# Kernel tuning notes

Measured on AMD Instinct MI355X. Metric: run time of the kernel, lower is better.

## Reference

```python
"""One inference step (DEPTH layers, here 1) of a hybrid decoder with parallel head groups.

Each layer: RMSNorm -> ONE combined input projection whose columns are split into
  [RG-LRU x-branch (D_REC) | RG-LRU gelu gate branch (D_REC) | q (D_ATTN) | k (N_KV*HD) | v (N_KV*HD)].
RG-LRU group: width-4 causal depthwise conv -> real-gated LRU (per-token lax.scan) -> * gelu(gate).
Attention group: sliding-window (self + 128 previous tokens) GQA with learned per-head sinks, NoPE, banded 128-blocks.
Each group output gets its own RMSNorm, groups are concatenated (width D_MODEL) -> ONE output projection,
residual add; then RMSNorm -> SwiGLU FFN -> residual add. Final RMSNorm.

Inputs:
  x_prompt (BATCH, SEQ, D_MODEL), x_sample (DEC_BATCH, DEC_SEQ, D_MODEL)
  cache_k_win, cache_v_win (DEPTH, DEC_BATCH, min(WINDOW, PAST_LEN), N_KV_HEADS, HEAD_DIM):
      K/V rows of positions PAST_LEN-W .. PAST_LEN-1 in chronological order
  state_conv (DEPTH, DEC_BATCH, CONV_W-1, D_REC): last 3 pre-conv RG-LRU branch inputs
  state_h (DEPTH, DEC_BATCH, D_REC): RG-LRU hidden state after position PAST_LEN-1
  followed by the layer weights (leading DEPTH axis) and final_norm_g (D_MODEL,).
Returns the tuple
  (y_prompt (BATCH, SEQ, D_MODEL), y_sample (DEC_BATCH, DEC_SEQ, D_MODEL),
   prompt_k_win, prompt_v_win (DEPTH, BATCH, min(WINDOW, SEQ), N_KV_HEADS, HEAD_DIM),
   prompt_conv (DEPTH, BATCH, CONV_W-1, D_REC), prompt_h (DEPTH, BATCH, D_REC),
   sample_k_win, sample_v_win (DEPTH, DEC_BATCH, min(WINDOW, PAST_LEN), N_KV_HEADS, HEAD_DIM),
   sample_conv (DEPTH, DEC_BATCH, CONV_W-1, D_REC), sample_h (DEPTH, DEC_BATCH, D_REC)).
"""
import jax, jax.numpy as jnp
from jax import lax

D_MODEL = 1024
BATCH = 8
SEQ = 2048
DEPTH = 1
DEC_BATCH = 128
DEC_SEQ = 1
PAST_LEN = 8192

D_MIX = D_MODEL
D_REC = D_MIX // 2
N_REC_BLOCKS = 8
REC_BLOCK = D_REC // N_REC_BLOCKS
CONV_W = 4
LRU_C = 8.0
N_HEADS = 8
HEAD_DIM = 64
N_KV_HEADS = 2
GQA_GROUP = N_HEADS // N_KV_HEADS
D_ATTN = N_HEADS * HEAD_DIM
D_KV = N_KV_HEADS * HEAD_DIM
WINDOW = 128
ATTN_BLOCK = 128
D_FF = -(-8 * D_MODEL // (3 * 256)) * 256
D_IN = 2 * D_REC + D_ATTN + 2 * D_KV
IN_SPLITS = (D_REC, 2 * D_REC, 2 * D_REC + D_ATTN, 2 * D_REC + D_ATTN + D_KV)
EPS = 1e-6


def _rmsnorm(x, g):
    xf = x.astype(jnp.float32)
    y = xf * lax.rsqrt(jnp.mean(xf * xf, axis=-1, keepdims=True) + EPS) * g.astype(jnp.float32)
    return y.astype(x.dtype)


def _causal_conv(x, buf, w, b):
    xp = jnp.concatenate([buf.astype(x.dtype), x], axis=1)
    T = x.shape[1]
    y = b + xp[:, 0:T] * w[0]
    for j in range(1, CONV_W):
        y = y + xp[:, j:j + T] * w[j]
    return y, xp[:, xp.shape[1] - (CONV_W - 1):]


def _block_diag(x, w, b):
    xb = x.reshape(x.shape[:-1] + (N_REC_BLOCKS, REC_BLOCK))
    y = jnp.einsum('btni,nij->btnj', xb, w.astype(jnp.float32))
    return y.reshape(x.shape) + b.astype(jnp.float32)


def _rglru(x, h0, gate_a_w, gate_a_b, gate_x_w, gate_x_b, lru_lambda):
    xf = x.astype(jnp.float32)
    r = jax.nn.sigmoid(_block_diag(xf, gate_a_w, gate_a_b))
    i = jax.nn.sigmoid(_block_diag(xf, gate_x_w, gate_x_b))
    log_a = -LRU_C * r * jax.nn.softplus(-lru_lambda.astype(jnp.float32))
    a = jnp.exp(log_a)
    u = jnp.sqrt(-jnp.expm1(2.0 * log_a)) * (i * xf)

    def step(h, au):
        a_t, u_t = au
        h = a_t * h + u_t
        return h, h

    h_last, hs = lax.scan(step, h0.astype(jnp.float32),
                          (jnp.swapaxes(a, 0, 1), jnp.swapaxes(u, 0, 1)))
    return jnp.swapaxes(hs, 0, 1), h_last


def _sink_attention(q, k, v, mask, sinks):
    s = jnp.einsum('bnqkgd,bnskd->bnkgqs', q.astype(jnp.float32), k.astype(jnp.float32)) * (HEAD_DIM ** -0.5)
    s = jnp.where(mask[None, :, None, None], s, -jnp.inf)
    sink = sinks.astype(jnp.float32).reshape(1, 1, N_KV_HEADS, GQA_GROUP, 1, 1)
    sink = jnp.broadcast_to(sink, s.shape[:-1] + (1,))
    p = jax.nn.softmax(jnp.concatenate([s, sink], axis=-1), axis=-1)[..., :-1]
    o = jnp.einsum('bnkgqs,bnskd->bnqkgd', p, v.astype(jnp.float32))
    return o.astype(q.dtype)


def _prompt_attention(q, k, v, sinks):
    B, T = q.shape[:2]
    nb = T // ATTN_BLOCK
    qb = q.reshape(B, nb, ATTN_BLOCK, N_KV_HEADS, GQA_GROUP, HEAD_DIM)
    kb = k.reshape(B, nb, ATTN_BLOCK, N_KV_HEADS, HEAD_DIM)
    vb = v.reshape(B, nb, ATTN_BLOCK, N_KV_HEADS, HEAD_DIM)

    def band(xb):
        prev = jnp.concatenate([jnp.zeros_like(xb[:, :1]), xb[:, :-1]], axis=1)
        return jnp.concatenate([prev, xb], axis=2)

    blk = jnp.arange(nb)[:, None, None] * ATTN_BLOCK
    qpos = blk + jnp.arange(ATTN_BLOCK)[None, :, None]
    kpos = blk - ATTN_BLOCK + jnp.arange(2 * ATTN_BLOCK)[None, None, :]
    mask = (kpos >= 0) & (kpos <= qpos) & (kpos >= qpos - WINDOW)
    o = _sink_attention(qb, band(kb), band(vb), mask, sinks)
    return o.reshape(B, T, D_ATTN)


def _sample_attention(q, k, v, k_buf, v_buf, sinks):
    B, T = q.shape[:2]
    Wb = k_buf.shape[1]
    k_all = jnp.concatenate([k_buf.astype(k.dtype), k], axis=1)
    v_all = jnp.concatenate([v_buf.astype(v.dtype), v], axis=1)
    qpos = Wb + jnp.arange(T)[:, None]
    kpos = jnp.arange(Wb + T)[None, :]
    mask = ((kpos <= qpos) & (kpos >= qpos - WINDOW))[None]
    o = _sink_attention(q[:, None], k_all[:, None], v_all[:, None], mask, sinks)
    return o.reshape(B, T, D_ATTN), k_all[:, T:], v_all[:, T:]


def _layer(x, conv_buf, h0, k_buf, v_buf, norm1_g, w_in, conv_w, conv_b, gate_a_w, gate_a_b,
           gate_x_w, gate_x_b, lru_lambda, attn_sinks, rec_norm_g, attn_norm_g, w_out,
           norm2_g, w_gate, w_up, w_down):
    B, T, _ = x.shape
    xn = _rmsnorm(x, norm1_g)
    z = jnp.einsum('btd,de->bte', xn, w_in)
    xr, gr, q, k, v = jnp.split(z, IN_SPLITS, axis=-1)
    if conv_buf is None:
        conv_buf = jnp.zeros((B, CONV_W - 1, D_REC), x.dtype)
        h0 = jnp.zeros((B, D_REC), jnp.float32)
    xc, new_conv = _causal_conv(xr, conv_buf, conv_w, conv_b)
    hs, h_last = _rglru(xc, h0, gate_a_w, gate_a_b, gate_x_w, gate_x_b, lru_lambda)
    rec = (hs * jax.nn.gelu(gr.astype(jnp.float32))).astype(x.dtype)
    q = q.reshape(B, T, N_KV_HEADS, GQA_GROUP, HEAD_DIM)
    k = k.reshape(B, T, N_KV_HEADS, HEAD_DIM)
    v = v.reshape(B, T, N_KV_HEADS, HEAD_DIM)
    if k_buf is None:
        att = _prompt_attention(q, k, v, attn_sinks)
        keep = min(WINDOW, T)
        new_k, new_v = k[:, T - keep:], v[:, T - keep:]
    else:
        att, new_k, new_v = _sample_attention(q, k, v, k_buf, v_buf, attn_sinks)
    mix = jnp.concatenate([_rmsnorm(rec, rec_norm_g), _rmsnorm(att, attn_norm_g)], axis=-1)
    h = x + jnp.einsum('bte,ed->btd', mix, w_out)
    hn = _rmsnorm(h, norm2_g)
    ff = jax.nn.silu(jnp.einsum('btd,df->btf', hn, w_gate)) * jnp.einsum('btd,df->btf', hn, w_up)
    y = h + jnp.einsum('btf,fd->btd', ff, w_down)
    return y, new_k, new_v, new_conv, h_last.astype(x.dtype)


def setup_inputs(seed: int = 0) -> dict:
    key = jax.random.key(seed)
    ks = jax.random.split(key, 24)
    f32 = jnp.float32
    w_buf = min(WINDOW, PAST_LEN)

    def nrm(k, shape, scale):
        return jax.random.normal(k, shape, f32) * scale

    def gain(k, shape):
        return 1.0 + 0.05 * jax.random.normal(k, shape, f32)

    a0 = jax.random.uniform(ks[14], (DEPTH, D_REC), f32, 0.9, 0.999)
    s = a0 ** (1.0 / LRU_C)
    lru_lambda = jnp.log(s) - jnp.log1p(-s)
    return {
        'x_prompt': nrm(ks[0], (BATCH, SEQ, D_MODEL), 1.0),
        'x_sample': nrm(ks[1], (DEC_BATCH, DEC_SEQ, D_MODEL), 1.0),
        'cache_k_win': nrm(ks[2], (DEPTH, DEC_BATCH, w_buf, N_KV_HEADS, HEAD_DIM), 1.0),
        'cache_v_win': nrm(ks[3], (DEPTH, DEC_BATCH, w_buf, N_KV_HEADS, HEAD_DIM), 1.0),
        'state_conv': nrm(ks[4], (DEPTH, DEC_BATCH, CONV_W - 1, D_REC), 1.0),
        'state_h': nrm(ks[5], (DEPTH, DEC_BATCH, D_REC), 0.5),
        'norm1_g': gain(ks[6], (DEPTH, D_MODEL)),
        'w_in': nrm(ks[7], (DEPTH, D_MODEL, D_IN), D_MODEL ** -0.5),
        'conv_w': nrm(ks[8], (DEPTH, CONV_W, D_REC), CONV_W ** -0.5),
        'conv_b': nrm(ks[9], (DEPTH, D_REC), 0.02),
        'gate_a_w': nrm(ks[10], (DEPTH, N_REC_BLOCKS, REC_BLOCK, REC_BLOCK), REC_BLOCK ** -0.5),
        'gate_a_b': nrm(ks[11], (DEPTH, D_REC), 0.02),
        'gate_x_w': nrm(ks[12], (DEPTH, N_REC_BLOCKS, REC_BLOCK, REC_BLOCK), REC_BLOCK ** -0.5),
        'gate_x_b': nrm(ks[13], (DEPTH, D_REC), 0.02),
        'lru_lambda': lru_lambda,
        'attn_sinks': nrm(ks[15], (DEPTH, N_HEADS), 0.5),
        'rec_norm_g': gain(ks[16], (DEPTH, D_REC)),
        'attn_norm_g': gain(ks[17], (DEPTH, D_ATTN)),
        'w_out': nrm(ks[18], (DEPTH, D_MIX, D_MODEL), D_MIX ** -0.5),
        'norm2_g': gain(ks[19], (DEPTH, D_MODEL)),
        'w_gate': nrm(ks[20], (DEPTH, D_MODEL, D_FF), D_MODEL ** -0.5),
        'w_up': nrm(ks[21], (DEPTH, D_MODEL, D_FF), D_MODEL ** -0.5),
        'w_down': nrm(ks[22], (DEPTH, D_FF, D_MODEL), D_FF ** -0.5),
        'final_norm_g': gain(ks[23], (D_MODEL,)),
    }


def reference(x_prompt, x_sample, cache_k_win, cache_v_win, state_conv, state_h,
              norm1_g, w_in, conv_w, conv_b, gate_a_w, gate_a_b, gate_x_w, gate_x_b,
              lru_lambda, attn_sinks, rec_norm_g, attn_norm_g, w_out, norm2_g,
              w_gate, w_up, w_down, final_norm_g):
    params = (norm1_g, w_in, conv_w, conv_b, gate_a_w, gate_a_b, gate_x_w, gate_x_b,
              lru_lambda, attn_sinks, rec_norm_g, attn_norm_g, w_out, norm2_g,
              w_gate, w_up, w_down)
    yp, ys = x_prompt, x_sample
    pk, pv, pc, ph = [], [], [], []
    sk, sv, sc, sh = [], [], [], []
    for l in range(DEPTH):
        p = [t[l] for t in params]
        yp, k1, v1, c1, h1 = _layer(yp, None, None, None, None, *p)
        ys, k2, v2, c2, h2 = _layer(ys, state_conv[l], state_h[l], cache_k_win[l], cache_v_win[l], *p)
        pk.append(k1); pv.append(v1); pc.append(c1); ph.append(h1)
        sk.append(k2); sv.append(v2); sc.append(c2); sh.append(h2)
    y_prompt = _rmsnorm(yp, final_norm_g)
    y_sample = _rmsnorm(ys, final_norm_g)
    return (y_prompt, y_sample, jnp.stack(pk), jnp.stack(pv), jnp.stack(pc), jnp.stack(ph),
            jnp.stack(sk), jnp.stack(sv), jnp.stack(sc), jnp.stack(sh))
```

## Files before the change

kernel.hip:

```cpp
#include <hip/hip_runtime.h>
#include <hip/hip_cooperative_groups.h>
#include <cstdio>
#include <cstdint>
namespace cg = cooperative_groups;
namespace pg8 {
#define PG8_LAS __attribute__((address_space(3)))
typedef unsigned short bf16_t;
typedef short bf16x8 __attribute__((ext_vector_type(8)));
typedef float f32x4 __attribute__((ext_vector_type(4)));
typedef unsigned u32x4 __attribute__((ext_vector_type(4)));
constexpr int BM = 256, BK = 64, HALF = 128, HTB = HALF * BK * 2  , STAGE_BYTES = 8 * HTB, NXCD = 8, WGM = 8;

__host__ __device__ __forceinline__ int lds_byte(int r, int c) { const int st = (r >> 4) * 2 + (c >> 5), rr = r & 15, cc = c & 31, ob = rr * 64 + cc * 2; return st * 1024 + (ob ^ (((ob >> 9) & 1) << 5)); }
__host__ __device__ __forceinline__ void stage_rc(int b, int& R, int& C) { const int st = b / 1024, sb = b % 1024, swz = sb ^ (((sb >> 9) & 1) << 5); R = (st >> 1) * 16 + swz / 64; C = (st & 1) * 32 + (swz % 64) / 2; }
__host__ __device__ __forceinline__ int perm32(int rho) { const int n = rho >> 4, i = rho & 15; return 8 * (i >> 2) + 4 * n + (i & 3); }

struct Unit { int pm, pn; };
struct Gemm { const bf16_t* A; const bf16_t* Bt; int M, N, K; };

struct StaticOrder {
    int nM, nN, nwg, G, c;
    __host__ __device__ void init(int M, int N, int G_, int c_) { nM = M / BM; nN = N / BM; nwg = nM * nN; G = G_; c = c_; }
    __host__ __device__ bool next(int i, Unit& u) const {
        const long L = (long)i * G + c; if (L >= nwg) return false;
        int wgid = (int)L; { const int q = nwg / NXCD, r = nwg % NXCD, xcd = wgid % NXCD, off = wgid / NXCD; wgid = (xcd < r ? xcd * (q + 1) : r * (q + 1) + (xcd - r) * q) + off; }
        const int nig = WGM * nN, gid = wgid / nig, fm = gid * WGM, gsz = (nM - fm) < WGM ? (nM - fm) : WGM;
        u.pm = fm + ((wgid % nig) % gsz); u.pn = (wgid % nig) / gsz; return true;
    }
    __device__ __forceinline__ void a_ready(const Unit&) const {}
    __device__ __forceinline__ void done(const Unit&) const {}
};

template <class Epi, class Sched, bool ALIGN_EPI = false, bool SP2 = false>
__device__ __forceinline__ void gemm_phase(PG8_LAS unsigned char* lds, const Gemm g, const Sched& S, const Epi& E) {
    int tid_ = threadIdx.x; asm volatile("" : "+v"(tid_));
    const int tid = tid_, wid = __builtin_amdgcn_readfirstlane(tid >> 6), lane = tid & 63, wr = wid >> 2, wc = wid & 3, fr = lane & 15, fq = lane >> 4;
    const int K = g.K, nt = K / BK;
    unsigned voffA[2], voffB[2];
#pragma unroll
    for (int i = 0; i < 2; ++i) { int R, C; stage_rc(tid * 16 + i * 8192, R, C); const int Rb = Epi::PERM ? ((R & ~31) + perm32(R & 31)) : R;
        voffA[i] = (unsigned)(R * K + C) * 2u; voffB[i] = (unsigned)(Rb * K + C) * 2u; }
    const size_t kstep = (size_t)(BK * 2);
    const size_t hstep = (size_t)HALF * K * 2;
    const size_t tstep = 2 * hstep;
    const unsigned ldsw = (unsigned)wid * 1024u;
    const int aoff = lds_byte(wr * 64 + fr, fq * 8), boff = lds_byte(wc * 32 + fr, fq * 8);
#define PG8_SA(b, h) (((b) * 2 + (h)) * HTB)
#define PG8_SB(b, h) ((4 + (b) * 2 + (h)) * HTB)
#define PG8_STAGE(bufoff, gbase, voff) do { _Pragma("unroll") for (int _i = 0; _i < 2; ++_i) \
        __builtin_amdgcn_global_load_lds((const unsigned*)((const char*)(gbase) + (voff)[_i]), (PG8_LAS unsigned*)(lds + (bufoff) + ldsw + _i * 8192), 16, 0, 0); } while (0)
#define PG8_LDA(dst, b, h) do { _Pragma("unroll") for (int m = 0; m < 4; ++m) _Pragma("unroll") for (int k = 0; k < 2; ++k) dst[m][k] = *(const PG8_LAS bf16x8*)(lds + PG8_SA(b, h) + aoff + m * 2048 + k * 1024); } while (0)
#define PG8_LDB(dst, b, h) do { _Pragma("unroll") for (int n = 0; n < 2; ++n) _Pragma("unroll") for (int k = 0; k < 2; ++k) dst[n][k] = *(const PG8_LAS bf16x8*)(lds + PG8_SB(b, h) + boff + n * 2048 + k * 1024); } while (0)
#define PG8_MMA(ai, bj, At, Bt) do { __builtin_amdgcn_s_setprio(1); _Pragma("unroll") for (int m = 0; m < 4; ++m) _Pragma("unroll") for (int n = 0; n < 2; ++n) _Pragma("unroll") for (int k = 0; k < 2; ++k) \
        acc[ai][bj][m][n] = __builtin_amdgcn_mfma_f32_16x16x32_bf16(Bt[n][k], At[m][k], acc[ai][bj][m][n], 0, 0, 0); __builtin_amdgcn_s_setprio(0); } while (0)
#define PG8_WAIT_V(n) asm volatile("s_waitcnt vmcnt(" #n ")" ::: "memory")
#define PG8_WAIT_L(n) asm volatile("s_waitcnt lgkmcnt(" #n ")" ::: "memory")
#define PG8_BAR __builtin_amdgcn_s_barrier()
#define PG8_SCHED __builtin_amdgcn_sched_barrier(0)
    Unit cur, nxt; int ui = 0;
    if (!S.next(0, cur)) return;
    f32x4 acc[2][2][4][2];
#pragma unroll
    for (int a = 0; a < 2; ++a)
#pragma unroll
        for (int b = 0; b < 2; ++b)
#pragma unroll
            for (int m = 0; m < 4; ++m)
#pragma unroll
                for (int n = 0; n < 2; ++n) acc[a][b][m][n] = (f32x4){0.f, 0.f, 0.f, 0.f};
    bf16x8 At[4][2], B0[2][2], B1[2][2];
    const char* cA = (const char*)g.A + (size_t)cur.pm * tstep; const char* cB = (const char*)g.Bt + (size_t)cur.pn * tstep;
    S.a_ready(cur);
    if constexpr (SP2) {
        PG8_STAGE(PG8_SB(0, 0), cB, voffB); PG8_STAGE(PG8_SB(0, 1), cB + hstep, voffB); PG8_STAGE(PG8_SA(0, 0), cA, voffA); PG8_STAGE(PG8_SA(0, 1), cA + hstep, voffA);
        if (wr == 1) PG8_BAR;
        PG8_WAIT_V(2); PG8_BAR;
        PG8_STAGE(PG8_SB(1, 0), cB + kstep, voffB); PG8_STAGE(PG8_SA(1, 0), cA + kstep, voffA); PG8_STAGE(PG8_SB(1, 1), cB + hstep + kstep, voffB);
        PG8_WAIT_V(6); PG8_BAR;
    } else {
        PG8_STAGE(PG8_SB(0, 0), cB, voffB); PG8_STAGE(PG8_SA(0, 0), cA, voffA); PG8_STAGE(PG8_SB(0, 1), cB + hstep, voffB); PG8_STAGE(PG8_SA(0, 1), cA + hstep, voffA);
        if (wr == 1) PG8_BAR;
        PG8_WAIT_V(4); PG8_BAR;
        PG8_STAGE(PG8_SB(1, 0), cB + kstep, voffB); PG8_STAGE(PG8_SA(1, 0), cA + kstep, voffA); PG8_STAGE(PG8_SB(1, 1), cB + hstep + kstep, voffB);
        PG8_WAIT_V(6); PG8_BAR;
    }
    for (;;) {
        const bool has_next = S.next(ui + 1, nxt);
        const char* nA = has_next ? (const char*)g.A + (size_t)nxt.pm * tstep : cA; const char* nB = has_next ? (const char*)g.Bt + (size_t)nxt.pn * tstep : cB;
        for (int t = 0; t < nt; t += 2) {
            const bool last = (t == nt - 2);
            const char* a1 = cA + (size_t)(t + 1) * kstep;
            const char* a2 = last ? nA : cA + (size_t)(t + 2) * kstep; const char* b2 = last ? nB : cB + (size_t)(t + 2) * kstep;
            const char* a3 = a2 + kstep; const char* b3 = b2 + kstep;
            if (last && has_next) S.a_ready(nxt);
            if constexpr (SP2) {
            PG8_LDB(B0, 0, 0); PG8_LDB(B1, 0, 1); PG8_SCHED; PG8_LDA(At, 0, 0); PG8_STAGE(PG8_SA(1, 1), a1 + hstep, voffA);
            PG8_WAIT_V(8); PG8_WAIT_L(0); PG8_BAR; PG8_MMA(0, 0, At, B0); PG8_MMA(0, 1, At, B1); PG8_BAR; PG8_SCHED;
            PG8_LDA(At, 0, 1); PG8_STAGE(PG8_SB(0, 0), b2, voffB); PG8_STAGE(PG8_SB(0, 1), b2 + hstep, voffB); PG8_STAGE(PG8_SA(0, 0), a2, voffA);
            PG8_WAIT_V(8); PG8_WAIT_L(0); PG8_BAR; PG8_MMA(1, 0, At, B0); PG8_MMA(1, 1, At, B1); PG8_BAR; PG8_SCHED;
            PG8_LDB(B0, 1, 0); PG8_LDB(B1, 1, 1); PG8_SCHED; PG8_LDA(At, 1, 0); PG8_STAGE(PG8_SA(0, 1), a2 + hstep, voffA);
            PG8_WAIT_V(8); PG8_WAIT_L(0); PG8_BAR; PG8_MMA(0, 0, At, B0); PG8_MMA(0, 1, At, B1); PG8_BAR; PG8_SCHED;
            PG8_LDA(At, 1, 1); PG8_STAGE(PG8_SB(1, 0), b3, voffB); PG8_STAGE(PG8_SB(1, 1), b3 + hstep, voffB); PG8_STAGE(PG8_SA(1, 0), a3, voffA);
            PG8_WAIT_V(8); PG8_WAIT_L(0); PG8_BAR; PG8_MMA(1, 0, At, B0); PG8_MMA(1, 1, At, B1); PG8_BAR; PG8_SCHED;
            } else {
            PG8_LDB(B0, 0, 0); PG8_SCHED; PG8_LDA(At, 0, 0); PG8_STAGE(PG8_SA(1, 1), a1 + hstep, voffA);
            PG8_WAIT_L(8); PG8_BAR; PG8_WAIT_L(0); PG8_MMA(0, 0, At, B0); PG8_BAR; PG8_SCHED;
            PG8_LDB(B1, 0, 1); PG8_STAGE(PG8_SB(0, 0), b2, voffB);
            PG8_BAR; PG8_WAIT_L(0); PG8_MMA(0, 1, At, B1); PG8_BAR;
            PG8_LDA(At, 0, 1); PG8_STAGE(PG8_SA(0, 0), a2, voffA);
            PG8_BAR; PG8_WAIT_L(0); PG8_MMA(1, 0, At, B0); PG8_BAR; PG8_SCHED;
            PG8_STAGE(PG8_SB(0, 1), b2 + hstep, voffB);
            PG8_WAIT_V(6); PG8_BAR; PG8_MMA(1, 1, At, B1); PG8_BAR;
            PG8_LDB(B0, 1, 0); PG8_SCHED; PG8_LDA(At, 1, 0); PG8_STAGE(PG8_SA(0, 1), a2 + hstep, voffA);
            PG8_WAIT_L(8); PG8_BAR; PG8_WAIT_L(0); PG8_MMA(0, 0, At, B0); PG8_BAR; PG8_SCHED;
            PG8_LDB(B1, 1, 1); PG8_STAGE(PG8_SB(1, 0), b3, voffB);
            PG8_BAR; PG8_WAIT_L(0); PG8_MMA(0, 1, At, B1); PG8_BAR;
            PG8_LDA(At, 1, 1); PG8_STAGE(PG8_SA(1, 0), a3, voffA);
            PG8_BAR; PG8_WAIT_L(0); PG8_MMA(1, 0, At, B0); PG8_BAR; PG8_SCHED;
            PG8_STAGE(PG8_SB(1, 1), b3 + hstep, voffB);
            PG8_WAIT_V(6); PG8_BAR; PG8_MMA(1, 1, At, B1); PG8_BAR;
            }
        }
        if constexpr (ALIGN_EPI) { if (wr == 0) PG8_BAR; }
        if constexpr (!Epi::AFTER_DRAIN) { E(acc, cur, wr, wc, fr, fq); S.done(cur); }
        if (!has_next) break;
#pragma unroll
        for (int a = 0; a < 2; ++a)
#pragma unroll
            for (int b = 0; b < 2; ++b)
#pragma unroll
                for (int m = 0; m < 4; ++m)
#pragma unroll
                    for (int n = 0; n < 2; ++n) acc[a][b][m][n] = (f32x4){0.f, 0.f, 0.f, 0.f};
        cur = nxt; cA = nA; cB = nB; ++ui;
        if constexpr (ALIGN_EPI) { if (wr == 1) PG8_BAR; }
    }
    PG8_WAIT_V(0);
    if constexpr (!ALIGN_EPI) { if (wr == 0) PG8_BAR; }
    PG8_BAR;
    if constexpr (Epi::AFTER_DRAIN) { E.fused(acc, cur, wr, wc, fr, fq, lds, wid, lane); S.done(cur); }
#undef PG8_SA
#undef PG8_SB
#undef PG8_STAGE
#undef PG8_LDA
#undef PG8_LDB
#undef PG8_MMA
#undef PG8_WAIT_V
#undef PG8_WAIT_L
#undef PG8_BAR
#undef PG8_SCHED
}
}

#define LAS __attribute__((address_space(3)))
typedef unsigned short bf16;
typedef short bf16x8 __attribute__((ext_vector_type(8)));
typedef float f32x4 __attribute__((ext_vector_type(4)));
typedef float f32x16 __attribute__((ext_vector_type(16)));
typedef unsigned u32x4 __attribute__((ext_vector_type(4)));
typedef unsigned u32x2 __attribute__((ext_vector_type(2)));
typedef float f32x2_t __attribute__((ext_vector_type(2)));
typedef __bf16 bf16x2_t __attribute__((ext_vector_type(2)));

constexpr int DM = 1024, TSEQ = 2048, NB = 8, MP = NB * TSEQ  , NS = 128  , MR = MP + NS  , MPAD = 16640  ;
constexpr int DREC = 512, DATT = 512, DKV = 128, DFF = 2816, DIN = 1792;
constexpr float EPS = 1e-6f;
constexpr int NWAVES = 8, NTHR = 512;
constexpr size_t OFF_Y = 0, OFF_PK = (size_t)MR * DM, OFF_PV = OFF_PK + 131072, OFF_PCONV = OFF_PV + 131072, OFF_PH = OFF_PCONV + 12288,
                 OFF_SK = OFF_PH + 4096, OFF_SV = OFF_SK + 2097152, OFF_SCONV = OFF_SV + 2097152, OFF_SH = OFF_SCONV + 196608, OUT_END = OFF_SH + 65536;
constexpr size_t MiB = 1u << 20;
constexpr size_t WS_RSQH = 0, WS_SUMA = 1 * MiB, WS_SUMH = 1 * MiB + 512 * 1024;
constexpr size_t WS_WIN = 2 * MiB, WS_WOUT = 6 * MiB, WS_WGU = 8 * MiB, WS_WD = 19 * MiB, WS_GWT = 25 * MiB;
constexpr size_t WS_MIX = 26 * MiB, WS_HB = 59 * MiB, WS_FF = 92 * MiB;
constexpr size_t WS_XN = 92 * MiB, WS_XR = 125 * MiB, WS_GR = 142 * MiB, WS_Q = 159 * MiB, WS_KB = 176 * MiB, WS_VT = 181 * MiB, WS_END = 186 * MiB;
static_assert(WS_MIX + (size_t)MPAD * DM * 2 <= WS_HB && WS_HB + (size_t)MPAD * DM * 2 <= WS_FF && WS_FF + (size_t)MPAD * DFF * 2 <= WS_END, "ws map");
static_assert(WS_GR - WS_XR == WS_Q - WS_GR, "xr/gr/q equally spaced");
static_assert(WS_XN + (size_t)MPAD * DM * 2 <= WS_XR && WS_XR + (size_t)MPAD * 512 * 2 <= WS_GR && WS_GR + (size_t)MPAD * 512 * 2 <= WS_Q && WS_Q + (size_t)MPAD * 512 * 2 <= WS_KB && WS_KB + (size_t)MPAD * 128 * 2 <= WS_VT, "ws map 2");
constexpr int LDS_BYTES = 132096;

struct Params {
    const float* in[24];
    float* out; unsigned char* ws;
};
typedef const __attribute__((address_space(4))) Params* KP;
__device__ __forceinline__ KP kargs() { KP q = (KP)__builtin_amdgcn_kernarg_segment_ptr(); asm volatile("" : "+s"(q)); return q; }
enum { I_XP = 0, I_XS, I_CK, I_CV, I_SCONV, I_SH, I_N1G, I_WIN, I_CONVW, I_CONVB, I_GAW, I_GAB, I_GXW, I_GXB, I_LAM, I_SINK, I_RNG, I_ANG, I_WOUT, I_N2G, I_WG, I_WU, I_WD, I_FNG };

__device__ __forceinline__ unsigned pk2(float lo, float hi) { f32x2_t v = {lo, hi}; bf16x2_t b = __builtin_convertvector(v, bf16x2_t); return __builtin_bit_cast(unsigned, b); }
__device__ __forceinline__ float bflo(unsigned w) { return __uint_as_float(w << 16); }
__device__ __forceinline__ float bfhi(unsigned w) { return __uint_as_float(w & 0xffff0000u); }
__device__ __forceinline__ float bf1(bf16 u) { return __uint_as_float((unsigned)u << 16); }
__device__ __forceinline__ float wave_sum(float v) {
#pragma unroll
    for (int o = 1; o < 64; o <<= 1) v += __shfl_xor(v, o);
    return v;
}
__device__ __forceinline__ float wave_max(float v) {
#pragma unroll
    for (int o = 1; o < 64; o <<= 1) v = fmaxf(v, __shfl_xor(v, o));
    return v;
}
__device__ __forceinline__ float sigmoidf_(float x) { return 1.0f / (1.0f + __expf(-x)); }
__device__ __forceinline__ float gelu_tanh(float x) { const float z = 0.7978845608028654f * (x + 0.044715f * x * x * x); const float e = __expf(2.0f * z); const float th = 1.0f - 2.0f / (e + 1.0f); return 0.5f * x * (1.0f + th); }

using pg8::Unit;
struct EpiIn {
    static constexpr bool PERM = true, AFTER_DRAIN = false;
    unsigned char* ws; float* out;
    __device__ __forceinline__ void operator()(const f32x4 (&acc)[2][2][4][2], const Unit& u, int wr, int wc, int fr, int fq) const {
        const int pn = u.pn;
        bf16* const KB = (bf16*)(ws + WS_KB); bf16* const VT = (bf16*)(ws + WS_VT);
#pragma unroll
        for (int ai = 0; ai < 2; ++ai)
#pragma unroll
            for (int m = 0; m < 4; ++m) {
                const int row = u.pm * 256 + ai * 128 + wr * 64 + m * 16 + fr;
                const bool isp = row < MP, iss = (row >= MP) && (row < MR);
                const int b = isp ? (row >> 11) : (row - MP), t = row & (TSEQ - 1);
#pragma unroll
                for (int bj = 0; bj < 2; ++bj) {
                    const int c = bj * 128 + wc * 32 + 8 * fq;
                    f32x4 v0 = acc[ai][bj][m][0], v1 = acc[ai][bj][m][1];
                    if (pn < 6) {
                        bf16* dst = (bf16*)(ws + WS_XR + (size_t)(pn >> 1) * (WS_GR - WS_XR));
                        const int col = (pn & 1) * 256 + c;
                        if (pn >= 4) { v0 = v0 * 0.125f; v1 = v1 * 0.125f; }
                        u32x4 w; w.x = pk2(v0[0], v0[1]); w.y = pk2(v0[2], v0[3]); w.z = pk2(v1[0], v1[1]); w.w = pk2(v1[2], v1[3]);
                        *(u32x4*)(dst + (size_t)row * 512 + col) = w;
                        if (pn < 2) {
                            float* o = nullptr;
                            if (isp && t >= TSEQ - 3) o = out + OFF_PCONV + (size_t)(b * 3 + (t - (TSEQ - 3))) * 512 + col;
                            if (iss) o = out + OFF_SCONV + (size_t)(b * 3 + 2) * 512 + col;
                            if (o) { *(f32x4*)o = v0; *(f32x4*)(o + 4) = v1; }
                        }
                    } else {
                        const int cc = wc * 32 + 8 * fq;
                        if (bj == 0) {
                            u32x4 w; w.x = pk2(v0[0], v0[1]); w.y = pk2(v0[2], v0[3]); w.z = pk2(v1[0], v1[1]); w.w = pk2(v1[2], v1[3]);
                            *(u32x4*)(KB + (size_t)row * 128 + cc) = w;
                        } else if (isp) {
                            const int kvh = cc >> 6, d0 = cc & 63;
                            bf16* vt = VT + ((size_t)(b * 2 + kvh) * 64 + d0) * TSEQ + t;
                            const unsigned w0 = pk2(v0[0], v0[1]), w1 = pk2(v0[2], v0[3]), w2 = pk2(v1[0], v1[1]), w3 = pk2(v1[2], v1[3]);
                            vt[0 * TSEQ] = (bf16)(w0 & 0xffff); vt[1 * TSEQ] = (bf16)(w0 >> 16); vt[2 * TSEQ] = (bf16)(w1 & 0xffff); vt[3 * TSEQ] = (bf16)(w1 >> 16);
                            vt[4 * TSEQ] = (bf16)(w2 & 0xffff); vt[5 * TSEQ] = (bf16)(w2 >> 16); vt[6 * TSEQ] = (bf16)(w3 & 0xffff); vt[7 * TSEQ] = (bf16)(w3 >> 16);
                        }
                        float* o = nullptr;
                        if (isp && t >= TSEQ - 128) o = out + (bj == 0 ? OFF_PK : OFF_PV) + (size_t)(b * 128 + (t - (TSEQ - 128))) * 128 + cc;
                        if (iss) o = out + (bj == 0 ? OFF_SK : OFF_SV) + (size_t)(b * 128 + 127) * 128 + cc;
                        if (o) { *(f32x4*)o = v0; *(f32x4*)(o + 4) = v1; }
                    }
                }
            }
    }
};
struct EpiOut {
    static constexpr bool PERM = false, AFTER_DRAIN = false;
    const float *xp, *xs; float* H; unsigned char* ws;
    __device__ __forceinline__ void operator()(const f32x4 (&acc)[2][2][4][2], const Unit& u, int wr, int wc, int fr, int fq) const {
        const int col0 = u.pn * 256 + wc * 32 + 4 * fq;
        bf16* const HB = (bf16*)(ws + WS_HB); float* const rsq = (float*)(ws + WS_RSQH);
#pragma unroll
        for (int ai = 0; ai < 2; ++ai)
#pragma unroll
            for (int m = 0; m < 4; ++m) {
                const int row = u.pm * 256 + ai * 128 + wr * 64 + m * 16 + fr;
                const bool real = row < MR;
                const float* xrow = row < MP ? xp + (size_t)row * DM : xs + (size_t)(row - MP) * DM;
                float s = 0.f;
#pragma unroll
                for (int bj = 0; bj < 2; ++bj)
#pragma unroll
                    for (int n = 0; n < 2; ++n) {
                        const int c = col0 + bj * 128 + n * 16;
                        f32x4 v = acc[ai][bj][m][n];
                        if (real) {
                            v = v + *(const f32x4*)(xrow + c);
                            *(f32x4*)(H + (size_t)row * DM + c) = v;
                        }
                        s += (v[0] * v[0] + v[1] * v[1]) + (v[2] * v[2] + v[3] * v[3]);
                        u32x2 w; w.x = pk2(v[0], v[1]); w.y = pk2(v[2], v[3]);
                        *(u32x2*)(HB + (size_t)row * DM + c) = w;
                    }
                s += __shfl_xor(s, 16); s += __shfl_xor(s, 32);
                if (fq == 0) atomicAdd(rsq + row, s);
            }
    }
};
struct EpiGU {
    static constexpr bool PERM = true, AFTER_DRAIN = false;
    unsigned char* ws;
    __device__ __forceinline__ void operator()(const f32x4 (&acc)[2][2][4][2], const Unit& u, int wr, int wc, int fr, int fq) const {
        const int col = u.pn * 128 + wc * 32 + 8 * fq;
        bf16* const FF = (bf16*)(ws + WS_FF); const float* const rsq = (const float*)(ws + WS_RSQH);
#pragma unroll
        for (int ai = 0; ai < 2; ++ai)
#pragma unroll
            for (int m = 0; m < 4; ++m) {
                const int row = u.pm * 256 + ai * 128 + wr * 64 + m * 16 + fr;
                const float r = rsqrtf(rsq[row] * (1.0f / DM) + EPS);
                float o[8];
#pragma unroll
                for (int n = 0; n < 2; ++n)
#pragma unroll
                    for (int e = 0; e < 4; ++e) { const float g = acc[ai][0][m][n][e] * r, uu = acc[ai][1][m][n][e] * r; o[4 * n + e] = g * sigmoidf_(g) * uu; }
                u32x4 w; w.x = pk2(o[0], o[1]); w.y = pk2(o[2], o[3]); w.z = pk2(o[4], o[5]); w.w = pk2(o[6], o[7]);
                *(u32x4*)(FF + (size_t)row * DFF + col) = w;
            }
    }
};
struct EpiDown {
    static constexpr bool PERM = false, AFTER_DRAIN = false;
    float* H;
    __device__ __forceinline__ void operator()(const f32x4 (&acc)[2][2][4][2], const Unit& u, int wr, int wc, int fr, int fq) const {
        const int col0 = u.pn * 256 + wc * 32 + 4 * fq;
#pragma unroll
        for (int ai = 0; ai < 2; ++ai)
#pragma unroll
            for (int m = 0; m < 4; ++m) {
                const int row = u.pm * 256 + ai * 128 + wr * 64 + m * 16 + fr;
                if (row < MR) {
#pragma unroll
                    for (int bj = 0; bj < 2; ++bj)
// ... 201 lines not shown
                const bf16x8 kf = *(const bf16x8*)(KB + ((size_t)b * TSEQ + kbase + pr) * 128 + kvh * 64 + 16 * s + 8 * h);
                S[kt] = MFMA32(kf, qf[s], S[kt]);
            }
        }
    }
    const float sink = p->in[I_SINK][wave];
    float m = sink;
#pragma unroll
    for (int kt = 0; kt < 5; ++kt) {
        const int kbase = q0 - 128 + 32 * kt;
#pragma unroll
        for (int i = 0; i < 16; ++i) {
            const int kl = 16 * (i >> 3) + 8 * h + (i & 7);
            bool valid = kbase >= 0;
            if (kt == 0) valid = valid && (kl >= r);
            if (kt == 4) valid = valid && (kl <= r);
            const float sv = valid ? S[kt][i] : -INFINITY;
            S[kt][i] = sv; m = fmaxf(m, sv);
        }
    }
    m = fmaxf(m, __shfl_xor(m, 32));
    float l = 0.f;
#pragma unroll
    for (int kt = 0; kt < 5; ++kt)
#pragma unroll
        for (int i = 0; i < 16; ++i) { const float pv = __expf(S[kt][i] - m); S[kt][i] = pv; l += pv; }
    l += __shfl_xor(l, 32);
    const float inv = 1.0f / (l + __expf(sink - m));
    f32x16 O[2];
#pragma unroll
    for (int dt = 0; dt < 2; ++dt)
#pragma unroll
        for (int i = 0; i < 16; ++i) O[dt][i] = 0.f;
#pragma unroll
    for (int kt = 0; kt < 5; ++kt) {
        const int kbase = q0 - 128 + 32 * kt;
        if (kbase >= 0) {
#pragma unroll
            for (int s2 = 0; s2 < 2; ++s2) {
                u32x4 pk; pk.x = pk2(S[kt][8 * s2 + 0], S[kt][8 * s2 + 1]); pk.y = pk2(S[kt][8 * s2 + 2], S[kt][8 * s2 + 3]);
                pk.z = pk2(S[kt][8 * s2 + 4], S[kt][8 * s2 + 5]); pk.w = pk2(S[kt][8 * s2 + 6], S[kt][8 * s2 + 7]);
                const bf16x8 pb = __builtin_bit_cast(bf16x8, pk);
#pragma unroll
                for (int dt = 0; dt < 2; ++dt) {
                    const bf16x8 vf = *(const bf16x8*)(VT + ((size_t)(b * 2 + kvh) * 64 + 32 * dt + r) * TSEQ + kbase + 16 * s2 + 8 * h);
                    O[dt] = MFMA32(vf, pb, O[dt]);
                }
            }
        }
    }
    float ss = 0.f;
#pragma unroll
    for (int dt = 0; dt < 2; ++dt)
#pragma unroll
        for (int i = 0; i < 16; ++i) { O[dt][i] *= inv; ss += O[dt][i] * O[dt][i]; }
    ss += __shfl_xor(ss, 32);
    if (h == 0) red[wave * 32 + r] = ss;
    __syncthreads();
    float tot = 0.f;
#pragma unroll
    for (int w = 0; w < 8; ++w) tot += red[w * 32 + r];
    const float rn = rsqrtf(tot * (1.0f / DATT) + EPS);
#pragma unroll
    for (int dt = 0; dt < 2; ++dt)
#pragma unroll
        for (int g4 = 0; g4 < 4; ++g4) {
            const int d = 32 * dt + 8 * g4 + 4 * h;
            const f32x4 gg = *(const f32x4*)(p->in[I_ANG] + wave * 64 + d);
            u32x2 w; w.x = pk2(O[dt][4 * g4 + 0] * rn * gg[0], O[dt][4 * g4 + 1] * rn * gg[1]); w.y = pk2(O[dt][4 * g4 + 2] * rn * gg[2], O[dt][4 * g4 + 3] * rn * gg[3]);
            *(u32x2*)(MIX + rowq * DM + 512 + wave * 64 + d) = w;
        }
    __syncthreads();
}

__device__ __forceinline__ void sample_unit(KP p, int b, LAS unsigned char* lds, int tid, int wave, int lane) {
    unsigned char* ws = p->ws;
    const size_t row = (size_t)MP + b;
    bf16* MIX = (bf16*)(ws + WS_MIX);
    LAS float* xs = (LAS float*)(lds + 12288);
    LAS float* redw = (LAS float*)(lds + 12288 + 2048);
    LAS float* qs = (LAS float*)(lds + 12288 + 4096);
    LAS float* ps = (LAS float*)(lds + 12288 + 8192);
    __syncthreads();
    {
        const int c = tid;
        const float* sc = p->in[I_SCONV] + (size_t)b * 1536;
        const float* cwg = p->in[I_CONVW];
        const float xr = p->out[OFF_SCONV + (size_t)(b * 3 + 2) * 512 + c];
        const float xc = p->in[I_CONVB][c] + sc[c] * cwg[c] + sc[512 + c] * cwg[512 + c] + sc[1024 + c] * cwg[1024 + c] + xr * cwg[1536 + c];
        xs[c] = xc;
        __syncthreads();
        const int n = c >> 6, jj = c & 63;
        const float* wa = p->in[I_GAW] + n * 4096 + jj; const float* wx = p->in[I_GXW] + n * 4096 + jj;
        float ya = p->in[I_GAB][c], yx = p->in[I_GXB][c];
#pragma unroll 8
        for (int i = 0; i < 64; ++i) { const float xv = xs[64 * n + i]; ya += xv * wa[i * 64]; yx += xv * wx[i * 64]; }
        const float ra = sigmoidf_(ya), ix = sigmoidf_(yx);
        const float la = -8.0f * ra * log1pf(__expf(-p->in[I_LAM][c]));
        const float a = __expf(la);
        const float u = sqrtf(fmaxf(1.0f - a * a, 0.f)) * ix * xc;
        const float hn = a * p->in[I_SH][(size_t)b * 512 + c] + u;
        p->out[OFF_SH + (size_t)b * 512 + c] = hn;
        const float gr = bf1(((const bf16*)(ws + WS_GR))[row * 512 + c]);
        const float rec = hn * gelu_tanh(gr);
        const float ssw = wave_sum(rec * rec);
        if (lane == 0) redw[wave] = ssw;
        __syncthreads();
        float tot = 0.f;
#pragma unroll
        for (int w = 0; w < 8; ++w) tot += redw[w];
        const float rn = rsqrtf(tot * (1.0f / DREC) + EPS);
        MIX[row * DM + c] = (bf16)(pk2(rec * rn * p->in[I_RNG][c], 0.f) & 0xffff);
    }
    {
        const int kvh = wave >> 2;
        const float qd = bf1(((const bf16*)(ws + WS_Q))[row * 512 + wave * 64 + lane]);
        qs[wave * 64 + lane] = qd;
        const float* kself = p->out + OFF_SK + (size_t)(b * 128 + 127) * 128 + kvh * 64;
        const float* vself = p->out + OFF_SV + (size_t)(b * 128 + 127) * 128 + kvh * 64;
        const float sself = wave_sum(qd * kself[lane]);
        asm volatile("s_waitcnt lgkmcnt(0)" ::: "memory");
        const float* kc = p->in[I_CK] + (size_t)b * 16384 + kvh * 64;
        float s0 = 0.f, s1 = 0.f;
        const f32x4* k0 = (const f32x4*)(kc + (size_t)lane * 128);
        const f32x4* k1 = (const f32x4*)(kc + (size_t)(lane + 64) * 128);
        const LAS f32x4* q4 = (const LAS f32x4*)(qs + wave * 64);
#pragma unroll 4
        for (int i = 0; i < 16; ++i) { const f32x4 qq = q4[i], a0 = k0[i], a1 = k1[i];
            s0 += (qq[0] * a0[0] + qq[1] * a0[1]) + (qq[2] * a0[2] + qq[3] * a0[3]);
            s1 += (qq[0] * a1[0] + qq[1] * a1[1]) + (qq[2] * a1[2] + qq[3] * a1[3]); }
        const float sink = p->in[I_SINK][wave];
        const float m = fmaxf(fmaxf(wave_max(fmaxf(s0, s1)), sself), sink);
        const float p0 = __expf(s0 - m), p1 = __expf(s1 - m), pself = __expf(sself - m);
        const float den = wave_sum(p0 + p1) + pself + __expf(sink - m);
        ps[wave * 128 + lane] = p0; ps[wave * 128 + 64 + lane] = p1;
        asm volatile("s_waitcnt lgkmcnt(0)" ::: "memory");
        const float* vc = p->in[I_CV] + (size_t)b * 16384 + kvh * 64 + lane;
        float o = pself * vself[lane];
#pragma unroll 8
        for (int k = 0; k < 128; ++k) o += ps[wave * 128 + k] * vc[(size_t)k * 128];
        o *= 1.0f / den;
        const float ssw = wave_sum(o * o);
        if (lane == 0) redw[8 + wave] = ssw;
        __syncthreads();
        float tot = 0.f;
#pragma unroll
        for (int w = 0; w < 8; ++w) tot += redw[8 + w];
        const float rn = rsqrtf(tot * (1.0f / DATT) + EPS);
        MIX[row * DM + 512 + wave * 64 + lane] = (bf16)(pk2(o * rn * p->in[I_ANG][wave * 64 + lane], 0.f) & 0xffff);
    }
    __syncthreads();
}

__global__ void __launch_bounds__(NTHR, 2) fwd_megakernel(Params p_unused) {
    extern __shared__ __attribute__((aligned(16))) unsigned char lds_[];
    cg::grid_group grid = cg::this_grid();
    LAS unsigned char* lds = (LAS unsigned char*)lds_;
    const int G = gridDim.x, bx = blockIdx.x;
#define PHASE_IDS int tid_ = threadIdx.x; asm volatile("" : "+v"(tid_)); const int tid = tid_, lane = tid & 63, wave = __builtin_amdgcn_readfirstlane(tid >> 6); (void)tid; (void)lane; (void)wave;

    { PHASE_IDS KP p = kargs(); p0_prologue(p, lds, bx * NWAVES + wave, G * NWAVES, wave, lane); }
    grid.sync();

    {
        KP p = kargs(); unsigned char* ws = p->ws;
        pg8::Gemm g{(const bf16*)(ws + WS_XN), (const bf16*)(ws + WS_WIN), MPAD, DIN, DM}; pg8::StaticOrder S; S.init(MPAD, DIN, G, bx);
        EpiIn E{ws, p->out};
        pg8::gemm_phase<EpiIn, pg8::StaticOrder, true, true>(lds, g, S, E);
    }
    grid.sync();

    {
        PHASE_IDS KP p = kargs();
        for (int i = tid; i < 2560; i += NTHR) ((LAS float*)lds)[i] = i < 2048 ? p->in[I_CONVW][i] : p->in[I_CONVB][i - 2048];
        __syncthreads();
        for (int u = bx; u < 640; u += G) {
            int tl_ = threadIdx.x; asm volatile("" : "+v"(tl_)); const int tid = tl_, lane = tl_ & 63;
            if (u < 256) scan_unit<false>(p, u >> 5, u & 31, lds, wave, lane);
            else if (u < 384) sample_unit(p, u - 256, lds, tid, wave, lane);
            else { const int a = u - 384; attn_unit(p, a >> 6, a & 63, lds + 12288, wave, lane); }
        }
    }
    grid.sync();

    {
        PHASE_IDS KP p = kargs();
        for (int u = bx; u < 512; u += G) {
            int tl_ = threadIdx.x; asm volatile("" : "+v"(tl_)); const int lane = tl_ & 63;
            if (u < 256) scan_unit<true>(p, u >> 5, u & 31, lds, wave, lane);
            else { const int a = u; attn_unit(p, a >> 6, a & 63, lds + 12288, wave, lane); }
        }
    }
    grid.sync();

    {
        KP p = kargs(); unsigned char* ws = p->ws;
        pg8::Gemm g{(const bf16*)(ws + WS_MIX), (const bf16*)(ws + WS_WOUT), MPAD, DM, DM}; pg8::StaticOrder S; S.init(MPAD, DM, G, bx);
        EpiOut E{p->in[I_XP], p->in[I_XS], p->out, ws};
        pg8::gemm_phase<EpiOut, pg8::StaticOrder, true, true>(lds, g, S, E);
    }
    grid.sync();

    {
        KP p = kargs(); unsigned char* ws = p->ws;
        pg8::Gemm g{(const bf16*)(ws + WS_HB), (const bf16*)(ws + WS_WGU), MPAD, 2 * DFF, DM}; pg8::StaticOrder S; S.init(MPAD, 2 * DFF, G, bx);
        EpiGU E{ws};
        pg8::gemm_phase<EpiGU, pg8::StaticOrder, true, true>(lds, g, S, E);
    }
    grid.sync();

    {
        KP p = kargs(); unsigned char* ws = p->ws;
        pg8::Gemm g{(const bf16*)(ws + WS_FF), (const bf16*)(ws + WS_WD), MPAD, DM, DFF}; pg8::StaticOrder S; S.init(MPAD, DM, G, bx);
        EpiDown E{p->out};
        pg8::gemm_phase<EpiDown, pg8::StaticOrder, true, true>(lds, g, S, E);
    }
    grid.sync();

    {
        PHASE_IDS KP p = kargs();
        const int gw = bx * NWAVES + wave, NGW = G * NWAVES;
        const f32x4* g4 = (const f32x4*)p->in[I_FNG] + lane;
        f32x4 gg[4];
#pragma unroll
        for (int j = 0; j < 4; ++j) gg[j] = g4[64 * j];
        for (int m = gw; m < MR; m += NGW) {
            f32x4* yr = (f32x4*)(p->out + (size_t)m * DM) + lane;
            f32x4 v[4]; float s = 0.f;
#pragma unroll
            for (int j = 0; j < 4; ++j) { v[j] = yr[64 * j]; s += (v[j].x * v[j].x + v[j].y * v[j].y) + (v[j].z * v[j].z + v[j].w * v[j].w); }
            const float rs = rsqrtf(wave_sum(s) * (1.f / DM) + EPS);
#pragma unroll
            for (int j = 0; j < 4; ++j) yr[64 * j] = v[j] * rs * gg[j];
        }
    }
}

extern "C" void kernel_launch(void* const* d_in, const int* in_sizes, int n_in, void* d_out, int out_size, void* d_ws, size_t ws_size, hipStream_t stream) {
    static int grid = 0;
    if (grid == 0) {
        int dev = 0, cus = 0, per_cu = 0;
        hipGetDevice(&dev);
        hipDeviceGetAttribute(&cus, hipDeviceAttributeMultiprocessorCount, dev);
        hipFuncSetAttribute((const void*)fwd_megakernel, hipFuncAttributeMaxDynamicSharedMemorySize, LDS_BYTES);
        hipOccupancyMaxActiveBlocksPerMultiprocessor(&per_cu, (const void*)fwd_megakernel, NTHR, LDS_BYTES);
        if (per_cu < 1) { fprintf(stderr, "kernel_launch: occupancy query says %d blocks/CU\n", per_cu); per_cu = 1; }
        (void)hipGetLastError();
        grid = cus;
        if (n_in != 24 || ws_size < WS_END || (size_t)out_size != OUT_END) fprintf(stderr, "kernel_launch: unexpected sizes n_in %d ws %zu out %d\n", n_in, ws_size, out_size);
    }
    Params p{};
    for (int i = 0; i < 24; ++i) p.in[i] = (const float*)d_in[i];
    p.out = (float*)d_out; p.ws = (unsigned char*)d_ws;
    void* args[] = {&p};
    hipError_t e = hipLaunchCooperativeKernel((const void*)fwd_megakernel, dim3(grid), dim3(NTHR), args, LDS_BYTES, stream);
    if (e != hipSuccess) fprintf(stderr, "cooperative launch failed: %s (grid %d)\n", hipGetErrorString(e), grid);
}
```

Baseline: 906.0 us.

## Replace cooperative grid.sync with hierarchical per-XCD atomic barrier

```diff
diff --git a/kernel.hip b/kernel.hip
--- a/kernel.hip
+++ b/kernel.hip
@@ -169,6 +169,7 @@
 constexpr size_t OFF_Y = 0, OFF_PK = (size_t)MR * DM, OFF_PV = OFF_PK + 131072, OFF_PCONV = OFF_PV + 131072, OFF_PH = OFF_PCONV + 12288,
                  OFF_SK = OFF_PH + 4096, OFF_SV = OFF_SK + 2097152, OFF_SCONV = OFF_SV + 2097152, OFF_SH = OFF_SCONV + 196608, OUT_END = OFF_SH + 65536;
 constexpr size_t MiB = 1u << 20;
+constexpr size_t WS_BAR = 512 * 1024, BAR_BYTES = 16384;
 constexpr size_t WS_RSQH = 0, WS_SUMA = 1 * MiB, WS_SUMH = 1 * MiB + 512 * 1024;
 constexpr size_t WS_WIN = 2 * MiB, WS_WOUT = 6 * MiB, WS_WGU = 8 * MiB, WS_WD = 19 * MiB, WS_GWT = 25 * MiB;
 constexpr size_t WS_MIX = 26 * MiB, WS_HB = 59 * MiB, WS_FF = 92 * MiB;
@@ -676,28 +677,123 @@
     __syncthreads();
 }
 
+#define XB_TMO      128
+#define XB_XCNT(j)  (256  + 64 * (j))
+#define XB_XSUB(j)  (1280 + 64 * (j))
+#define XB_XGEN(j)  (2304 + 64 * (j))
+#define XB_TOP      3328
+#define XB_TOPGEN   3392
+#define XCD_BAR_WORDS 3456
+#define XB_SPIN_CAP (1u << 18)
+
+__device__ __forceinline__ unsigned xb_ld(unsigned* p)              { return __hip_atomic_load(p, __ATOMIC_RELAXED, __HIP_MEMORY_SCOPE_AGENT); }
+__device__ __forceinline__ unsigned xb_add(unsigned* p, unsigned v) { return __hip_atomic_fetch_add(p, v, __ATOMIC_RELAXED, __HIP_MEMORY_SCOPE_AGENT); }
+__device__ __forceinline__ unsigned xb_xcc_id() { return (unsigned)__builtin_amdgcn_s_getreg((3 << 11) | 20) & 0xFu; }
+#define XB_SPIN(cond, bar) do { unsigned _sp = 0; while (cond) { __builtin_amdgcn_s_sleep(1); \
+    if ((++_sp & 255u) == 0u) { if (xb_ld(&(bar)[XB_TMO])) break; if (_sp > XB_SPIN_CAP) { atomicAdd(&(bar)[XB_TMO], 1u); break; } } } } while (0)
+
+struct XcdBarrier {
+    unsigned* bar; unsigned x;
+    volatile LAS unsigned* st;
+};
+
+__device__ __forceinline__ XcdBarrier xcd_barrier_post(unsigned* bar, volatile LAS unsigned* st) {
+    XcdBarrier b; b.bar = bar; b.x = xb_xcc_id(); b.st = st;
+    if (threadIdx.x == 0) (void)xb_add(&bar[XB_XCNT(b.x)], 1u);
+    return b;
+}
+__device__ __forceinline__ void xcd_barrier_complete(unsigned* bar, unsigned x, unsigned& nloc, unsigned& nx) {
+    const unsigned G = gridDim.x * gridDim.y * gridDim.z;
+    unsigned sum, cnt, mine, sp = 0u;
+    for (;;) {
+        sum = 0u; cnt = 0u; mine = 0u;
+#pragma unroll
+        for (unsigned j = 0; j < 16; ++j) { const unsigned c = xb_ld(&bar[XB_XCNT(j)]); sum += c; cnt += (c > 0u) ? 1u : 0u; mine = (j == x) ? c : mine; }
+        if (sum == G) break;
+        __builtin_amdgcn_s_sleep(1);
+        if ((++sp & 255u) == 0u) { if (xb_ld(&bar[XB_TMO])) break; if (sp > XB_SPIN_CAP) { atomicAdd(&bar[XB_TMO], 1u); break; } }
+    }
+    nloc = mine > 0u ? mine : 1u; nx = cnt > 0u ? cnt : 1u;
+}
+
+__device__ __forceinline__ void xcd_barrier(const XcdBarrier& b) {
+    asm volatile("s_waitcnt vmcnt(0)" ::: "memory");
+    __syncthreads();
+    if (threadIdx.x == 0) {
+        unsigned* bar = b.bar;
+        __builtin_amdgcn_s_waitcnt(0);
+        unsigned nloc = b.st[0], nx = b.st[1];
+        if (nloc == 0u) { xcd_barrier_complete(bar, b.x, nloc, nx); b.st[0] = nloc; b.st[1] = nx; }
+        const unsigned old = xb_add(&bar[XB_XSUB(b.x)], 1u);
+        const unsigned gen = old / nloc;
+        if (old + 1u == (gen + 1u) * nloc) {
+            __builtin_amdgcn_fence(__ATOMIC_RELEASE, "agent");
+            asm volatile("s_waitcnt vmcnt(0)" ::: "memory");
+            const unsigned og = xb_add(&bar[XB_TOP], 1u);
+            const unsigned tg = og / nx;
+            if (og + 1u == (tg + 1u) * nx) xb_add(&bar[XB_TOPGEN], 1u);
+            else XB_SPIN(xb_ld(&bar[XB_TOPGEN]) == tg, bar);
+            __builtin_amdgcn_fence(__ATOMIC_ACQUIRE, "agent");
+            xb_add(&bar[XB_XGEN(b.x)], 1u);
+            asm volatile("s_waitcnt vmcnt(0)" ::: "memory");
+        } else {
+            XB_SPIN(xb_ld(&bar[XB_XGEN(b.x)]) == gen, bar);
+            __builtin_amdgcn_fence(__ATOMIC_ACQUIRE, "agent");
+            asm volatile("s_waitcnt vmcnt(0)" ::: "memory");
+        }
+    }
+    __syncthreads();
+}
+
+#ifndef REP_P0
+#define REP_P0 1
+#endif
+#ifndef REP_P1
+#define REP_P1 1
+#endif
+#ifndef REP_P4
+#define REP_P4 1
+#endif
+#ifndef REP_SYNC
+#define REP_SYNC 0
+#endif
+#ifndef REP_P2
+#define REP_P2 1
+#endif
+#ifndef REP_P2B
+#define REP_P2B 1
+#endif
 __global__ void __launch_bounds__(NTHR, 2) fwd_megakernel(Params p_unused) {
     extern __shared__ __attribute__((aligned(16))) unsigned char lds_[];
     cg::grid_group grid = cg::this_grid();
     LAS unsigned char* lds = (LAS unsigned char*)lds_;
     const int G = gridDim.x, bx = blockIdx.x;
+    if (threadIdx.x < 2) ((LAS unsigned*)(lds + 131072))[threadIdx.x] = 0u;
+    __syncthreads();
+    XcdBarrier bar;
+    { KP p = kargs(); unsigned char* ws = p->ws;
+      if (ws == nullptr) grid.sync();
+      bar = xcd_barrier_post((unsigned*)(ws + WS_BAR), (volatile LAS unsigned*)(lds + 131072)); }
+#define GRID_SYNC() xcd_barrier(bar)
 #define PHASE_IDS int tid_ = threadIdx.x; asm volatile("" : "+v"(tid_)); const int tid = tid_, lane = tid & 63, wave = __builtin_amdgcn_readfirstlane(tid >> 6); (void)tid; (void)lane; (void)wave;
 
-    { PHASE_IDS KP p = kargs(); p0_prologue(p, lds, bx * NWAVES + wave, G * NWAVES, wave, lane); }
-    grid.sync();
-
-    {
+    for (int rep = 0; rep < REP_P0; ++rep) { PHASE_IDS KP p = kargs(); p0_prologue(p, lds, bx * NWAVES + wave, G * NWAVES, wave, lane); }
+    GRID_SYNC();
+
+    for (int rep = 0; rep < REP_SYNC; ++rep) GRID_SYNC();
+    for (int rep = 0; rep < REP_P1; ++rep) {
         KP p = kargs(); unsigned char* ws = p->ws;
         pg8::Gemm g{(const bf16*)(ws + WS_XN), (const bf16*)(ws + WS_WIN), MPAD, DIN, DM}; pg8::StaticOrder S; S.init(MPAD, DIN, G, bx);
         EpiIn E{ws, p->out};
         pg8::gemm_phase<EpiIn, pg8::StaticOrder, true, true>(lds, g, S, E);
     }
-    grid.sync();
+    GRID_SYNC();
 
     {
         PHASE_IDS KP p = kargs();
         for (int i = tid; i < 2560; i += NTHR) ((LAS float*)lds)[i] = i < 2048 ? p->in[I_CONVW][i] : p->in[I_CONVB][i - 2048];
         __syncthreads();
+        for (int rep = 0; rep < REP_P2; ++rep)
         for (int u = bx; u < 640; u += G) {
             int tl_ = threadIdx.x; asm volatile("" : "+v"(tl_)); const int tid = tl_, lane = tl_ & 63;
             if (u < 256) scan_unit<false>(p, u >> 5, u & 31, lds, wave, lane);
@@ -705,17 +801,18 @@
             else { const int a = u - 384; attn_unit(p, a >> 6, a & 63, lds + 12288, wave, lane); }
         }
     }
-    grid.sync();
+    GRID_SYNC();
 
     {
         PHASE_IDS KP p = kargs();
+        for (int rep = 0; rep < REP_P2B; ++rep)
         for (int u = bx; u < 512; u += G) {
             int tl_ = threadIdx.x; asm volatile("" : "+v"(tl_)); const int lane = tl_ & 63;
             if (u < 256) scan_unit<true>(p, u >> 5, u & 31, lds, wave, lane);
             else { const int a = u; attn_unit(p, a >> 6, a & 63, lds + 12288, wave, lane); }
         }
     }
-    grid.sync();
+    GRID_SYNC();
 
     {
         KP p = kargs(); unsigned char* ws = p->ws;
@@ -723,15 +820,15 @@
         EpiOut E{p->in[I_XP], p->in[I_XS], p->out, ws};
         pg8::gemm_phase<EpiOut, pg8::StaticOrder, true, true>(lds, g, S, E);
     }
-    grid.sync();
-
-    {
+    GRID_SYNC();
+
+    for (int rep = 0; rep < REP_P4; ++rep) {
         KP p = kargs(); unsigned char* ws = p->ws;
         pg8::Gemm g{(const bf16*)(ws + WS_HB), (const bf16*)(ws + WS_WGU), MPAD, 2 * DFF, DM}; pg8::StaticOrder S; S.init(MPAD, 2 * DFF, G, bx);
         EpiGU E{ws};
         pg8::gemm_phase<EpiGU, pg8::StaticOrder, true, true>(lds, g, S, E);
     }
-    grid.sync();
+    GRID_SYNC();
 
     {
         KP p = kargs(); unsigned char* ws = p->ws;
@@ -739,7 +836,7 @@
         EpiDown E{p->out};
         pg8::gemm_phase<EpiDown, pg8::StaticOrder, true, true>(lds, g, S, E);
     }
-    grid.sync();
+    GRID_SYNC();
 
     {
         PHASE_IDS KP p = kargs();
@@ -773,6 +870,7 @@
         grid = cus;
         if (n_in != 24 || ws_size < WS_END || (size_t)out_size != OUT_END) fprintf(stderr, "kernel_launch: unexpected sizes n_in %d ws %zu out %d\n", n_in, ws_size, out_size);
     }
+    hipMemsetAsync((unsigned char*)d_ws + WS_BAR, 0, BAR_BYTES, stream);
     Params p{};
     for (int i = 0; i < 24; ++i) p.in[i] = (const float*)d_in[i];
     p.out = (float*)d_out; p.ws = (unsigned char*)d_ws;
```

Result: faster. 744.6 us (-17.8%).
